# Kernel tuning notes

Measured on AMD Instinct MI355X. Metric: run time of the kernel, lower is better.

The kernel has to match this reference:

```python
"""Two layers of a hybrid decoder trunk with parallel head groups (Hymba-style).

Each layer applies two sandwich-normalised, adaLN-modulated sub-layers:
  1. token mixing: one combined input projection whose columns are split into
     (a) sliding-window GQA with learned per-head attention sinks and partial
         rotary (first quarter of each head dim), window 128, banded blocks;
     (b) a causal multi-scale pooling mixer (trailing means over 2/4/8/16
         positions minus the token, per-group linear map, per-channel scale);
     head-group outputs are concatenated and passed through one output projection.
  2. channel mixing: dense SwiGLU FFN.

Inputs:  x (BATCH, SEQ, D_MODEL) float32, c (BATCH, D_MODEL) float32,
         positions (BATCH, SEQ) int32, plus per-layer parameters stacked on a
         leading DEPTH axis.
Output:  (BATCH, SEQ, D_MODEL) residual stream after DEPTH layers.
"""
import jax, jax.numpy as jnp
from jax import lax
import numpy as np

D_MODEL = 1024
BATCH = 8
SEQ = 8192
DEPTH = 2

MIX_WIDTH = D_MODEL
ATTN_WIDTH = MIX_WIDTH // 2
POOL_WIDTH = MIX_WIDTH - ATTN_WIDTH
HEAD_DIM = 64
N_HEADS = ATTN_WIDTH // HEAD_DIM
N_KV_HEADS = 2
GROUP = N_HEADS // N_KV_HEADS
KV_WIDTH = N_KV_HEADS * HEAD_DIM
WINDOW = 128
BLOCK = 128
ROT_DIM = HEAD_DIM // 4
ROPE_THETA = 500000.0
POOL_WINDOWS = (2, 4, 8, 16)
N_POOL_GROUPS = len(POOL_WINDOWS)
POOL_GROUP_WIDTH = POOL_WIDTH // N_POOL_GROUPS
IN_WIDTH = ATTN_WIDTH + 2 * KV_WIDTH + POOL_WIDTH
D_FF = ((int(np.ceil(8 * D_MODEL / 3)) + 255) // 256) * 256
N_MOD = 6
EPS = 1e-6
NEG_INF = -1e30


def rms_norm(x, g):
    xf = x.astype(jnp.float32)
    y = xf * lax.rsqrt(jnp.mean(xf * xf, axis=-1, keepdims=True) + EPS)
    return (y * g.astype(jnp.float32)).astype(x.dtype)


def partial_rotary(t, positions):
    inv_freq = ROPE_THETA ** (-jnp.arange(0, ROT_DIM, 2, dtype=jnp.float32) / ROT_DIM)
    ang = positions.astype(jnp.float32)[:, :, None] * inv_freq
    cos = jnp.cos(ang)[:, :, None, :]
    sin = jnp.sin(ang)[:, :, None, :]
    tf = t.astype(jnp.float32)
    half = ROT_DIM // 2
    t1, t2, rest = tf[..., :half], tf[..., half:ROT_DIM], tf[..., ROT_DIM:]
    rot = jnp.concatenate([t1 * cos - t2 * sin, t2 * cos + t1 * sin, rest], axis=-1)
    return rot.astype(t.dtype)


def sliding_window_attention_with_sinks(q, k, v, sinks):
    B, S = q.shape[0], q.shape[1]
    nb = S // BLOCK
    qb = q.reshape(B, nb, BLOCK, N_KV_HEADS, GROUP, HEAD_DIM)
    kb = k.reshape(B, nb, BLOCK, N_KV_HEADS, HEAD_DIM)
    vb = v.reshape(B, nb, BLOCK, N_KV_HEADS, HEAD_DIM)
    pad = ((0, 0), (1, 0), (0, 0), (0, 0), (0, 0))
    k_cat = jnp.concatenate([jnp.pad(kb, pad)[:, :-1], kb], axis=2)
    v_cat = jnp.concatenate([jnp.pad(vb, pad)[:, :-1], vb], axis=2)
    scores = jnp.einsum("bnqkgd,bnskd->bnkgqs", qb, k_cat).astype(jnp.float32)
    scores = scores * (HEAD_DIM ** -0.5)
    qi = jnp.arange(BLOCK)[:, None]
    kj = jnp.arange(2 * BLOCK)[None, :]
    diff = qi + BLOCK - kj
    blk = jnp.arange(nb)[:, None, None]
    key_abs = blk * BLOCK + kj[None] - BLOCK
    valid = (diff[None] >= 0) & (diff[None] < WINDOW) & (key_abs >= 0)
    scores = jnp.where(valid[None, :, None, None], scores, NEG_INF)
    sink = jnp.broadcast_to(
        sinks.astype(jnp.float32).reshape(1, 1, N_KV_HEADS, GROUP, 1, 1),
        scores.shape[:-1] + (1,))
    probs = jax.nn.softmax(jnp.concatenate([scores, sink], axis=-1), axis=-1)[..., :-1]
    out = jnp.einsum("bnkgqs,bnskd->bnqkgd", probs.astype(v.dtype), v_cat)
    return out.reshape(B, S, N_HEADS * HEAD_DIM)


def causal_pool_mixer(u, pool_w, pool_scale):
    S = u.shape[1]
    t = jnp.arange(S, dtype=jnp.float32)[None, :, None]
    outs = []
    for gi, w in enumerate(POOL_WINDOWS):
        ug = u[..., gi * POOL_GROUP_WIDTH:(gi + 1) * POOL_GROUP_WIDTH].astype(jnp.float32)
        cs = jnp.pad(jnp.cumsum(ug, axis=1), ((0, 0), (1, 0), (0, 0)))
        upper = cs[:, 1:]
        lower = jnp.pad(cs, ((0, 0), (w - 1, 0), (0, 0)))[:, :S]
        count = jnp.minimum(t + 1.0, float(w))
        pooled = (upper - lower) / count - ug
        outs.append(jnp.einsum("bsc,cd->bsd", pooled.astype(u.dtype), pool_w[gi]))
    return jnp.concatenate(outs, axis=-1) * pool_scale


def setup_inputs(seed: int = 0) -> dict:
    key = jax.random.key(seed)
    ks = jax.random.split(key, 20)
    f32 = jnp.float32
    def nrm(k, shape, scale):
        return jax.random.normal(k, shape, f32) * scale
    x = jax.random.normal(ks[0], (BATCH, SEQ, D_MODEL), f32)
    c = jax.random.normal(ks[1], (BATCH, D_MODEL), f32)
    offsets = jax.random.randint(ks[2], (BATCH, 1), 0, 4096, dtype=jnp.int32)
    positions = (offsets + jnp.arange(SEQ, dtype=jnp.int32)[None, :]).astype(jnp.int32)
    return {
        "x": x,
        "c": c,
        "positions": positions,
        "ada_w": nrm(ks[3], (DEPTH, D_MODEL, N_MOD * D_MODEL), D_MODEL ** -0.5),
        "ada_b": nrm(ks[4], (DEPTH, N_MOD * D_MODEL), 0.02),
        "w_in": nrm(ks[5], (DEPTH, D_MODEL, IN_WIDTH), D_MODEL ** -0.5),
        "b_in": nrm(ks[6], (DEPTH, IN_WIDTH), 0.02),
        "sinks": nrm(ks[7], (DEPTH, N_HEADS), 1.0),
        "pool_w": nrm(ks[8], (DEPTH, N_POOL_GROUPS, POOL_GROUP_WIDTH, POOL_GROUP_WIDTH), POOL_GROUP_WIDTH ** -0.5),
        "pool_scale": 1.0 + nrm(ks[9], (DEPTH, POOL_WIDTH), 0.1),
        "w_out": nrm(ks[10], (DEPTH, MIX_WIDTH, D_MODEL), MIX_WIDTH ** -0.5),
        "w_gate": nrm(ks[11], (DEPTH, D_MODEL, D_FF), D_MODEL ** -0.5),
        "w_up": nrm(ks[12], (DEPTH, D_MODEL, D_FF), D_MODEL ** -0.5),
        "w_down": nrm(ks[13], (DEPTH, D_FF, D_MODEL), D_FF ** -0.5),
        "g_pre_mix": 1.0 + nrm(ks[14], (DEPTH, D_MODEL), 0.02),
        "g_post_mix": 1.0 + nrm(ks[15], (DEPTH, D_MODEL), 0.02),
        "g_pre_ffn": 1.0 + nrm(ks[16], (DEPTH, D_MODEL), 0.02),
        "g_post_ffn": 1.0 + nrm(ks[17], (DEPTH, D_MODEL), 0.02),
    }


def reference(x, c, positions, ada_w, ada_b, w_in, b_in, sinks, pool_w, pool_scale,
              w_out, w_gate, w_up, w_down, g_pre_mix, g_post_mix, g_pre_ffn, g_post_ffn):
    B, S = x.shape[0], x.shape[1]
    c_act = jax.nn.silu(c)
    for l in range(DEPTH):
        mod = c_act @ ada_w[l] + ada_b[l]
        shift_m, scale_m, gate_m, shift_f, scale_f, gate_f = [
            m[:, None, :] for m in jnp.split(mod, N_MOD, axis=-1)]

        h = rms_norm(x, g_pre_mix[l]) * (1.0 + scale_m) + shift_m
        proj = h @ w_in[l] + b_in[l]
        q, k, v, u = jnp.split(
            proj, [ATTN_WIDTH, ATTN_WIDTH + KV_WIDTH, ATTN_WIDTH + 2 * KV_WIDTH], axis=-1)
        q = partial_rotary(q.reshape(B, S, N_HEADS, HEAD_DIM), positions)
        k = partial_rotary(k.reshape(B, S, N_KV_HEADS, HEAD_DIM), positions)
        v = v.reshape(B, S, N_KV_HEADS, HEAD_DIM)
        attn_out = sliding_window_attention_with_sinks(q, k, v, sinks[l])
        pool_out = causal_pool_mixer(u, pool_w[l], pool_scale[l])
        mix = jnp.concatenate([attn_out, pool_out], axis=-1) @ w_out[l]
        x = x + gate_m * rms_norm(mix, g_post_mix[l])

        h = rms_norm(x, g_pre_ffn[l]) * (1.0 + scale_f) + shift_f
        f = (jax.nn.silu(h @ w_gate[l]) * (h @ w_up[l])) @ w_down[l]
        x = x + gate_f * rms_norm(f, g_post_ffn[l])
    return x
```

## Files before the change

### kernel.hip

```cpp
#include <hip/hip_runtime.h>
#include <hip/hip_cooperative_groups.h>
#include <cstdio>
#include <cstdint>
namespace cg = cooperative_groups;
#define LAS __attribute__((address_space(3)))
namespace pg8 {
#define PG8_LAS __attribute__((address_space(3)))
typedef unsigned short bf16_t;
typedef short bf16x8 __attribute__((ext_vector_type(8)));
typedef float f32x4 __attribute__((ext_vector_type(4)));
typedef unsigned u32x4 __attribute__((ext_vector_type(4)));
constexpr int BM = 256, BK = 64, HALF = 128, HTB = HALF * BK * 2  , STAGE_BYTES = 8 * HTB, NXCD = 8, WGM = 8;

__host__ __device__ __forceinline__ int lds_byte(int r, int c) { const int st = (r >> 4) * 2 + (c >> 5), rr = r & 15, cc = c & 31, ob = rr * 64 + cc * 2; return st * 1024 + (ob ^ (((ob >> 9) & 1) << 5)); }
__host__ __device__ __forceinline__ void stage_rc(int b, int& R, int& C) { const int st = b / 1024, sb = b % 1024, swz = sb ^ (((sb >> 9) & 1) << 5); R = (st >> 1) * 16 + swz / 64; C = (st & 1) * 32 + (swz % 64) / 2; }
__host__ __device__ __forceinline__ int perm32(int rho) { const int n = rho >> 4, i = rho & 15; return 8 * (i >> 2) + 4 * n + (i & 3); }

struct Unit { int pm, pn; };
struct Gemm { const bf16_t* A; const bf16_t* Bt; int M, N, K; };

struct StaticOrder {
    int nM, nN, nwg, G, c;
    __host__ __device__ void init(int M, int N, int G_, int c_) { nM = M / BM; nN = N / BM; nwg = nM * nN; G = G_; c = c_; }
    __host__ __device__ bool next(int i, Unit& u) const {
// ... 257 lines not shown
constexpr size_t WS_PROJ = 320 * MiB;
constexpr size_t WS_CONCAT = 480 * MiB;
constexpr size_t WS_ACT = 320 * MiB;
constexpr size_t WS_XA = 672 * MiB;
constexpr size_t WS_XB = 800 * MiB;
constexpr size_t WS_END = 928 * MiB;

constexpr int RING_BYTES = 131072;
constexpr int LDS_BYTES = 147456;

struct Args {
    const float* x; const float* c; const int* pos; const float* ada_w; const float* ada_b; const float* w_in; const float* b_in;
    const float* sinks; const float* pool_w; const float* pool_scale; const float* w_out; const float* w_gate; const float* w_up;
    const float* w_down; const float* g_pre_mix; const float* g_post_mix; const float* g_pre_ffn; const float* g_post_ffn;
    float* out; unsigned char* ws;
};

__device__ __constant__ double c_inv_freq[8] = {1.0, 0.19392274474868576, 0.03760603093086393, 0.007292664737217109,
                                                0.001414213562373095, 0.0002742481756762073, 5.318295896944988e-05, 1.031338537721246e-05};

__device__ __forceinline__ unsigned pk2(float lo, float hi) { return pg8::cvt_pk_bf16(lo, hi); }
__device__ __forceinline__ float bf_lo(unsigned w) { return __uint_as_float(w << 16); }
__device__ __forceinline__ float bf_hi(unsigned w) { return __uint_as_float(w & 0xffff0000u); }
__device__ __forceinline__ float wave_sum(float v) {
#pragma unroll
    for (int o = 1; o < 64; o <<= 1) v += __shfl_xor(v, o);
    return v;
}

namespace pg8 {
struct EpiInProj {
    static constexpr bool PERM = true, AFTER_DRAIN = false;
    bf16_t* O; const float* bias; const float* cs;
    __device__ __forceinline__ void operator()(const f32x4 (&acc)[2][2][4][2], const Unit& u, int wr, int wc, int fr, int fq) const {
        const int row0 = u.pm * BM + wr * 64 + fr; const int colt = u.pn * BM; const int col0 = colt + wc * 32 + 8 * fq;
        f32x4 bv[2][2];
#pragma unroll
        for (int bj = 0; bj < 2; ++bj)
#pragma unroll
            for (int n = 0; n < 2; ++n) bv[bj][n] = *(const f32x4*)(bias + col0 + bj * HALF + 4 * n);
        const bool rot_wave = (colt < 640) && ((wc & 1) == 0);
#pragma unroll
        for (int ai = 0; ai < 2; ++ai)
#pragma unroll
        for (int mh = 0; mh < 2; ++mh) {
            f32x4 cc[2][4];
#pragma unroll
            for (int mm = 0; mm < 2; ++mm)
#pragma unroll
                for (int q = 0; q < 4; ++q) cc[mm][q] = (f32x4){1.f, 1.f, 1.f, 1.f};
            if (rot_wave && fq < 2) {
#pragma unroll
                for (int mm = 0; mm < 2; ++mm) { const float* cr = cs + (size_t)(row0 + ai * HALF + (2 * mh + mm) * 16) * 16;
#pragma unroll
                    for (int q = 0; q < 4; ++q) cc[mm][q] = *(const f32x4*)(cr + 4 * q); }
            }
#pragma unroll
            for (int mm = 0; mm < 2; ++mm) {
                const int m = 2 * mh + mm;
                const int row = row0 + ai * HALF + m * 16;
                bf16_t* rowp = O + (size_t)row * INW + col0;
#pragma unroll
                for (int bj = 0; bj < 2; ++bj) {
                    f32x4 v0 = acc[ai][bj][m][0] + bv[bj][0], v1 = acc[ai][bj][m][1] + bv[bj][1];
                    const int cb = colt + bj * HALF;
                    if (rot_wave && cb < 640) {
                        f32x4 p0, p1;
#pragma unroll
                        for (int e = 0; e < 4; ++e) { p0[e] = __shfl_xor(v0[e], 16); p1[e] = __shfl_xor(v1[e], 16); }
                        if (fq == 0) { v0 = v0 * cc[mm][0] - p0 * cc[mm][2]; v1 = v1 * cc[mm][1] - p1 * cc[mm][3]; }
                        else if (fq == 1) { v0 = v0 * cc[mm][0] + p0 * cc[mm][2]; v1 = v1 * cc[mm][1] + p1 * cc[mm][3]; }
                    }
                    if (cb < 512) { v0 = v0 * 0.125f; v1 = v1 * 0.125f; }
                    u32x4 w; w.x = cvt_pk_bf16(v0[0], v0[1]); w.y = cvt_pk_bf16(v0[2], v0[3]); w.z = cvt_pk_bf16(v1[0], v1[1]); w.w = cvt_pk_bf16(v1[2], v1[3]);
                    *(u32x4*)(rowp + bj * HALF) = w;
                }
            }
        }
    }
};
struct EpiSwiGLU {
    static constexpr bool PERM = true, AFTER_DRAIN = false;
    bf16_t* O;
    __device__ __forceinline__ void operator()(const f32x4 (&acc)[2][2][4][2], const Unit& u, int wr, int wc, int fr, int fq) const {
        typedef float f32x2 __attribute__((ext_vector_type(2)));
        const int row0 = u.pm * BM + wr * 64 + fr; const int col0 = u.pn * HALF + wc * 32 + 8 * fq;
#pragma unroll
        for (int ai = 0; ai < 2; ++ai)
#pragma unroll
            for (int m = 0; m < 4; ++m) {
                bf16_t* rowp = O + (size_t)(row0 + ai * HALF + m * 16) * DFF + col0;
                f32x2 G[4], U[4], t[4], r[4];
#pragma unroll
                for (int n = 0; n < 2; ++n) { G[2 * n] = (f32x2){acc[ai][0][m][n][0], acc[ai][0][m][n][1]}; G[2 * n + 1] = (f32x2){acc[ai][0][m][n][2], acc[ai][0][m][n][3]};
                                              U[2 * n] = (f32x2){acc[ai][1][m][n][0], acc[ai][1][m][n][1]}; U[2 * n + 1] = (f32x2){acc[ai][1][m][n][2], acc[ai][1][m][n][3]}; }
#pragma unroll
                for (int q = 0; q < 4; ++q) { t[q].x = __builtin_amdgcn_exp2f(G[q].x); t[q].y = __builtin_amdgcn_exp2f(G[q].y); }
#pragma unroll
                for (int q = 0; q < 4; ++q) { t[q] = t[q] + 1.0f; r[q] = G[q] * U[q]; }
#pragma unroll
                for (int q = 0; q < 4; ++q) { t[q].x = __builtin_amdgcn_rcpf(t[q].x); t[q].y = __builtin_amdgcn_rcpf(t[q].y); }
#pragma unroll
                for (int q = 0; q < 4; ++q) r[q] = r[q] * t[q];
                u32x4 w; w.x = cvt_pk_bf16(r[0].x, r[0].y); w.y = cvt_pk_bf16(r[1].x, r[1].y); w.z = cvt_pk_bf16(r[2].x, r[2].y); w.w = cvt_pk_bf16(r[3].x, r[3].y);
                *(u32x4*)rowp = w;
            }
    }
};
struct DualOrder {
    StaticOrder so; int c, rounds, hot;
    __device__ bool next(int i, Unit& u) const { if (hot) { if (i >= rounds) return false; u.pm = (c % 8) * 2 + ((c / 8) & 1); u.pn = ((c / 8) >> 1) & 3; return true; } return so.next(i, u); }
    __device__ __forceinline__ void a_ready(const Unit&) const {}
    __device__ __forceinline__ void done(const Unit&) const {}
};
}

__device__ __forceinline__ void transpose_item(const float* W, int K, int N, bf16* WT, int drow0, LAS float* scr, int k0, int n0, int lane, float wscale = 1.0f) {
#pragma unroll
    for (int ih = 0; ih < 32; ih += 16) {
        float tv[16];
#pragma unroll
        for (int i = 0; i < 16; ++i) tv[i] = __builtin_nontemporal_load(W + (size_t)(k0 + 2 * (ih + i) + (lane >> 5)) * N + n0 + (lane & 31));
#pragma unroll
        for (int i = 0; i < 16; ++i) scr[(2 * (ih + i) + (lane >> 5)) * 33 + (lane & 31)] = tv[i] * wscale;
    }
    asm volatile("s_waitcnt lgkmcnt(0)" ::: "memory");
    const int c = lane & 7;
#pragma unroll
    for (int j = 0; j < 4; ++j) { const int n = (lane >> 3) + 8 * j; const LAS float* s = scr + (8 * c) * 33 + n;
        v4u o; o.x = pk2(s[0 * 33], s[1 * 33]); o.y = pk2(s[2 * 33], s[3 * 33]); o.z = pk2(s[4 * 33], s[5 * 33]); o.w = pk2(s[6 * 33], s[7 * 33]);
        *(v4u*)(WT + (size_t)(drow0 + n) * K + k0 + 8 * c) = o; }
    asm volatile("s_waitcnt lgkmcnt(0)" ::: "memory");
}

__device__ __forceinline__ void prologue(const Args& a, LAS unsigned char* lds) {
    int tid_ = threadIdx.x; asm volatile("" : "+v"(tid_)); const int tid = tid_, lane = tid & 63, wave = tid >> 6;
    unsigned char* ws = a.ws;
    __syncthreads();
    {
        LAS float* sc = (LAS float*)lds;
        for (int i = tid; i < NB * DM; i += 512) { const float v = a.c[i]; sc[i] = v / (1.0f + __expf(-v)); }
        __syncthreads();
        float* modp = (float*)(ws + WS_MODP);
        for (int item = blockIdx.x; item < DEPTH * KCH * 12; item += gridDim.x) {
            const int l = item / (KCH * 12), r = item % (KCH * 12), kc = r / 12, cb = r % 12, n = cb * 512 + tid;
            constexpr int KPI = DM / KCH;
            const float* w = a.ada_w + ((size_t)l * DM + kc * KPI) * NMODW + n;
            float acc[8];
#pragma unroll
            for (int b = 0; b < 8; ++b) acc[b] = 0.f;
#pragma unroll 1
            for (int kh = 0; kh < KPI; kh += 16) {
                float wv[16];
#pragma unroll
                for (int k = 0; k < 16; ++k) wv[k] = __builtin_nontemporal_load(w + (size_t)(kh + k) * NMODW);
#pragma unroll
                for (int k = 0; k < 16; ++k) {
                    const LAS float* sp = sc + kc * KPI + kh + k;
#pragma unroll
                    for (int b = 0; b < 8; ++b) acc[b] += sp[b * DM] * wv[k];
                    if ((k & 3) == 3) asm volatile("" ::: "memory");
                }
            }
#pragma unroll
            for (int b = 0; b < 8; ++b) modp[((size_t)(l * KCH + kc) * 8 + b) * NMODW + n] = acc[b];
        }
        __syncthreads();
    }
    {
        float* cs = (float*)(ws + WS_CS);
        for (int idx = blockIdx.x * 512 + tid; idx < T * 8; idx += gridDim.x * 512) {
            const int row = idx >> 3, j = idx & 7;
            const double rev = (double)a.pos[row] * c_inv_freq[j] * 0.15915494309189535;
            const float fr = (float)(rev - floor(rev));
            cs[(size_t)row * 16 + j] = __builtin_amdgcn_cosf(fr);
            cs[(size_t)row * 16 + 8 + j] = __builtin_amdgcn_sinf(fr);
        }
    }
    {
        LAS float* scr = (LAS float*)(lds + wave * 16384);
        const int gw = blockIdx.x * 8 + wave, ngw = gridDim.x * 8;
        constexpr int I_IN = 16 * 40, I_OUT = 16 * 32, I_G = 16 * 88, I_D = 44 * 32, I_P = 4 * 8;
        constexpr int PER_L = I_IN + I_OUT + 2 * I_G + I_D + I_P;
        for (int it = gw; it < DEPTH * PER_L; it += ngw) {
            const int l = it / PER_L; int r = it % PER_L;
            unsigned char* wl = ws + WS_W + (size_t)l * W_LAYER;
            if (r < I_IN) { const int kb = r / 40, nb = r % 40; transpose_item(a.w_in + (size_t)l * DM * INW, DM, INW, (bf16*)(wl + W_IN), 32 * nb, scr, 64 * kb, 32 * nb, lane); continue; } r -= I_IN;
            if (r < I_OUT) { const int kb = r / 32, nb = r % 32; transpose_item(a.w_out + (size_t)l * DM * DM, DM, DM, (bf16*)(wl + W_OUT), 32 * nb, scr, 64 * kb, 32 * nb, lane); continue; } r -= I_OUT;
            if (r < 2 * I_G) { const int up = r >= I_G; if (up) r -= I_G; const int kb = r / 88, nb = r % 88, n0 = 32 * nb;
                transpose_item((up ? a.w_up : a.w_gate) + (size_t)l * DM * DFF, DM, DFF, (bf16*)(wl + W_GU), 256 * (n0 >> 7) + (n0 & 127) + (up ? 128 : 0), scr, 64 * kb, n0, lane, up ? -0.6931471805599453f : -1.4426950408889634f); continue; } r -= 2 * I_G;
            if (r < I_D) { const int kb = r / 32, nb = r % 32; transpose_item(a.w_down + (size_t)l * DFF * DM, DFF, DM, (bf16*)(wl + W_DN), 32 * nb, scr, 64 * kb, 32 * nb, lane); continue; } r -= I_D;
            { const int gi = r / 8, q = r % 8, kb = q / 4, nb = q % 4;
              transpose_item(a.pool_w + ((size_t)l * 4 + gi) * 128 * 128, 128, 128, (bf16*)(wl + W_PW) + (size_t)gi * 128 * 128, 32 * nb, scr, 64 * kb, 32 * nb, lane); }
        }
    }
}

__device__ __forceinline__ float mod_val(const Args& a, int l, int b, int idx, int col) {
    const float* modp = (const float*)(a.ws + WS_MODP);
    const int n = idx * DM + col;
    float s = a.ada_b[l * NMODW + n];
#pragma unroll
    for (int kc = 0; kc < KCH; ++kc) s += modp[((size_t)(l * KCH + kc) * 8 + b) * NMODW + n];
    return s;
}
__device__ __forceinline__ float mod_fin(const Args& a, int l, int b, int idx, int col) {
    return ((const float*)(a.ws + WS_MODF))[((size_t)(l * 8 + b)) * NMODW + idx * DM + col];
}
__device__ __forceinline__ void mod_finalize(const Args& a) {
    float* modf = (float*)(a.ws + WS_MODF);
    for (int i = blockIdx.x * 512 + threadIdx.x; i < DEPTH * 8 * NMODW; i += gridDim.x * 512) {
        const int l = i / (8 * NMODW), r = i % (8 * NMODW), b = r / NMODW, n = r % NMODW;
        modf[i] = mod_val(a, l, b, n / DM, n % DM);
    }
}
__device__ __forceinline__ void unpack8(const v4u w, float (&f)[8]) {
#pragma unroll
    for (int e = 0; e < 4; ++e) { f[2 * e] = bf_lo(w[e]); f[2 * e + 1] = bf_hi(w[e]); }
}
__device__ __forceinline__ v4u pack8(const float (&f)[8]) { return (v4u){pk2(f[0], f[1]), pk2(f[2], f[3]), pk2(f[4], f[5]), pk2(f[6], f[7])}; }
__device__ __forceinline__ void rowwise_phase(const Args& a, LAS unsigned char* lds, bool from_partials, bool has_y, bool has_h, bool xin_bf, int xout_mode,
        const void* xin, const bf16* y, float* xout, bf16* xoutb, bf16* hout,
        int l_y, int gate_idx, const float* g_post, int l_h, int shift_idx, int scale_idx, const float* g_pre) {
    int tid_ = threadIdx.x; asm volatile("" : "+v"(tid_)); const int tid = tid_, lane = tid & 63, wave = tid >> 6;
    LAS float* vec = (LAS float*)lds;
    for (int tile = blockIdx.x; tile < T / 256; tile += gridDim.x) {
        const int b = tile / (SEQ / 256);
        __syncthreads();
        for (int col = tid; col < DM; col += 512) {
            if (from_partials) {
                if (has_y) vec[col] = mod_val(a, l_y, b, gate_idx, col) * g_post[col];
                if (has_h) { vec[DM + col] = g_pre[col] * (1.0f + mod_val(a, l_h, b, scale_idx, col)); vec[2 * DM + col] = mod_val(a, l_h, b, shift_idx, col); }
            } else {
                if (has_y) vec[col] = mod_fin(a, l_y, b, gate_idx, col) * g_post[col];
                if (has_h) { vec[DM + col] = g_pre[col] * (1.0f + mod_fin(a, l_h, b, scale_idx, col)); vec[2 * DM + col] = mod_fin(a, l_h, b, shift_idx, col); }
            }
        }
        __syncthreads();
#pragma unroll 1
        for (int r = wave * 4; r < 256; r += 32) {
            float v[4][2][8]; v4u yv[4][2];
#pragma unroll
            for (int h = 0; h < 4; ++h)
#pragma unroll
                for (int j = 0; j < 2; ++j) { const size_t off = ((size_t)tile * 256 + r + h) * DM + 8 * lane + 512 * j;
                    if (xin_bf) unpack8(__builtin_nontemporal_load((const v4u*)((const bf16*)xin + off)), v[h][j]);
                    else { const f32x4 p0 = __builtin_nontemporal_load((const f32x4*)((const float*)xin + off)), p1 = __builtin_nontemporal_load((const f32x4*)((const float*)xin + off + 4));
                        v[h][j][0] = p0.x; v[h][j][1] = p0.y; v[h][j][2] = p0.z; v[h][j][3] = p0.w; v[h][j][4] = p1.x; v[h][j][5] = p1.y; v[h][j][6] = p1.z; v[h][j][7] = p1.w; }
                    yv[h][j] = has_y ? __builtin_nontemporal_load((const v4u*)(y + off)) : (v4u){0u, 0u, 0u, 0u}; }
            if (has_y) {
                float rstd[4];
#pragma unroll
                for (int h = 0; h < 4; ++h) { float ss = 0.f;
#pragma unroll
                    for (int j = 0; j < 2; ++j) { float yf[8]; unpack8(yv[h][j], yf);
#pragma unroll
                        for (int e = 0; e < 8; ++e) ss += yf[e] * yf[e]; }
                    rstd[h] = __builtin_amdgcn_rsqf(wave_sum(ss) * (1.0f / DM) + EPS); }
#pragma unroll
                for (int j = 0; j < 2; ++j) { const LAS float* gpp = vec + 8 * lane + 512 * j; const f32x4 g0 = *(const LAS f32x4*)gpp, g1 = *(const LAS f32x4*)(gpp + 4);
                    const float gp[8] = {g0.x, g0.y, g0.z, g0.w, g1.x, g1.y, g1.z, g1.w};
#pragma unroll
                    for (int h = 0; h < 4; ++h) { float yf[8]; unpack8(yv[h][j], yf);
#pragma unroll
                        for (int e = 0; e < 8; ++e) v[h][j][e] += gp[e] * (yf[e] * rstd[h]); } }
            }
            if (xout_mode == 1) {
#pragma unroll
                for (int h = 0; h < 4; ++h)
#pragma unroll
                    for (int j = 0; j < 2; ++j) { float* o = xout + ((size_t)tile * 256 + r + h) * DM + 8 * lane + 512 * j;
                        __builtin_nontemporal_store((f32x4){v[h][j][0], v[h][j][1], v[h][j][2], v[h][j][3]}, (f32x4*)o); __builtin_nontemporal_store((f32x4){v[h][j][4], v[h][j][5], v[h][j][6], v[h][j][7]}, (f32x4*)(o + 4)); }
            } else if (xout_mode == 2) {
#pragma unroll
                for (int h = 0; h < 4; ++h)
#pragma unroll
                    for (int j = 0; j < 2; ++j) { const v4u w = pack8(v[h][j]);
                        __builtin_nontemporal_store(w, (v4u*)(xoutb + ((size_t)tile * 256 + r + h) * DM + 8 * lane + 512 * j));
                        unpack8(w, v[h][j]); }
            }
            if (has_h) {
                float rstd[4];
#pragma unroll
                for (int h = 0; h < 4; ++h) { float ss = 0.f;
#pragma unroll
                    for (int j = 0; j < 2; ++j)
#pragma unroll
                        for (int e = 0; e < 8; ++e) ss += v[h][j][e] * v[h][j][e];
                    rstd[h] = __builtin_amdgcn_rsqf(wave_sum(ss) * (1.0f / DM) + EPS); }
#pragma unroll
                for (int j = 0; j < 2; ++j) { const LAS float* gsp = vec + DM + 8 * lane + 512 * j; const LAS float* shp = vec + 2 * DM + 8 * lane + 512 * j;
                    const f32x4 a0 = *(const LAS f32x4*)gsp, a1 = *(const LAS f32x4*)(gsp + 4), b0 = *(const LAS f32x4*)shp, b1 = *(const LAS f32x4*)(shp + 4);
                    const float gs[8] = {a0.x, a0.y, a0.z, a0.w, a1.x, a1.y, a1.z, a1.w}, sh[8] = {b0.x, b0.y, b0.z, b0.w, b1.x, b1.y, b1.z, b1.w};
#pragma unroll
                    for (int h = 0; h < 4; ++h) { float hv[8];
#pragma unroll
                        for (int e = 0; e < 8; ++e) hv[e] = v[h][j][e] * rstd[h] * gs[e] + sh[e];
                        *(v4u*)(hout + ((size_t)tile * 256 + r + h) * DM + 8 * lane + 512 * j) = pack8(hv); } }
            }
        }
    }
}

__device__ __forceinline__ void attn_phase(LAS unsigned char* lds, const bf16* PROJ, bf16* CONCAT, const float* sinks) {
    int tid_ = threadIdx.x; asm volatile("" : "+v"(tid_)); const int tid = tid_, lane = tid & 63, wave = tid >> 6, fr = lane & 15, fq = lane >> 4;
    LAS bf16* Ks = (LAS bf16*)lds;
    LAS bf16* Vt = (LAS bf16*)(lds + 36864);
    v4u kv[4], vv[4];
#define ATT_LOAD_KV(uu) do { const int kh_ = (uu) & 1, n_ = ((uu) >> 1) & 63, b_ = (uu) >> 7; const long rb_ = (long)b_ * SEQ + n_ * 128 - 128; \
        _Pragma("unroll") for (int i = 0; i < 4; ++i) { const int kj = lane + 64 * i; kv[i] = (v4u){0u, 0u, 0u, 0u}; vv[i] = (v4u){0u, 0u, 0u, 0u}; \
            if (n_ > 0 || kj >= 128) { const bf16* p = PROJ + (size_t)(rb_ + kj) * INW + kh_ * 64 + wave * 8; kv[i] = *(const v4u*)(p + 512); vv[i] = *(const v4u*)(p + 640); } } } while (0)
    if ((int)blockIdx.x < NB * 64 * 2) ATT_LOAD_KV((int)blockIdx.x);
    for (int u = blockIdx.x; u < NB * 64 * 2; u += gridDim.x) {
        const int kh = u & 1, n = (u >> 1) & 63, b = u >> 7;
        const int g = wave >> 1, h = kh * 4 + g;
        const size_t qrow0 = (size_t)b * SEQ + n * 128 + (wave & 1) * 64 + fr;
        bf16x8 qf[4][2];
#pragma unroll
        for (int i = 0; i < 4; ++i) { const bf16* qp = PROJ + (qrow0 + 16 * i) * INW + h * 64 + 8 * fq; qf[i][0] = __builtin_nontemporal_load((const bf16x8*)qp); qf[i][1] = __builtin_nontemporal_load((const bf16x8*)(qp + 32)); }
#pragma unroll
        for (int i = 0; i < 4; ++i) { const int kj = lane + 64 * i;
            *(LAS v4u*)(Ks + kj * 72 + wave * 8) = kv[i];
#pragma unroll
            for (int e = 0; e < 4; ++e) { Vt[(wave * 8 + 2 * e) * 272 + kj] = (bf16)(vv[i][e] & 0xffffu); Vt[(wave * 8 + 2 * e + 1) * 272 + kj] = (bf16)(vv[i][e] >> 16); } }
        __syncthreads();
        if (u + (int)gridDim.x < NB * 64 * 2) ATT_LOAD_KV(u + (int)gridDim.x);
        const float sink = sinks[h];
        const int firstblk = (n == 0);
#pragma unroll
        for (int p = 0; p < 2; ++p) {
            const int q16a = (wave & 1) * 4 + 2 * p, kt0 = q16a;
            f32x4 st[2][10];
#pragma unroll
            for (int t = 0; t < 10; ++t) {
                const LAS bf16* kp = Ks + (16 * (kt0 + t) + fr) * 72 + 8 * fq;
                const bf16x8 k0 = *(const LAS bf16x8*)kp, k1 = *(const LAS bf16x8*)(kp + 32);
#pragma unroll
                for (int x = 0; x < 2; ++x) {
                    if (x + 8 - t == 9 || x + 8 - t == -1) { st[x][t] = (f32x4){-1e30f, -1e30f, -1e30f, -1e30f}; continue; }
                    f32x4 acc = (f32x4){0.f, 0.f, 0.f, 0.f};
                    acc = __builtin_amdgcn_mfma_f32_16x16x32_bf16(k0, qf[2 * p + x][0], acc, 0, 0, 0);
                    acc = __builtin_amdgcn_mfma_f32_16x16x32_bf16(k1, qf[2 * p + x][1], acc, 0, 0, 0);
                    st[x][t] = acc;
                }
            }
            float inv[2];
#pragma unroll
            for (int x = 0; x < 2; ++x) {
                float mx = -1e30f;
#pragma unroll
                for (int t = 0; t < 10; ++t) {
                    const int D = x + 8 - t;
                    if (D == 9 || D == -1) continue;
                    const bool tile_off = firstblk && (kt0 + t < 8);
#pragma unroll
                    for (int r = 0; r < 4; ++r) { const int dl = fr - 4 * fq - r;
                        bool valid = !tile_off;
                        if (D == 8) valid = valid && (dl < 0);
                        if (D == 0) valid = valid && (dl >= 0);
                        const float sv = valid ? st[x][t][r] : -1e30f; st[x][t][r] = sv; mx = fmaxf(mx, sv); }
                }
                mx = fmaxf(mx, __shfl_xor(mx, 16)); mx = fmaxf(mx, __shfl_xor(mx, 32)); mx = fmaxf(mx, sink);
                const float mb = mx * LOG2E;
                float lsum = 0.f;
#pragma unroll
                for (int t = 0; t < 10; ++t) {
                    const int D = x + 8 - t;
                    if (D == 9 || D == -1) { st[x][t] = (f32x4){0.f, 0.f, 0.f, 0.f}; continue; }
#pragma unroll
                    for (int r = 0; r < 4; ++r) { const float pe = __builtin_amdgcn_exp2f(st[x][t][r] * LOG2E - mb); st[x][t][r] = pe; lsum += pe; }
                }
                lsum += __shfl_xor(lsum, 16); lsum += __shfl_xor(lsum, 32); lsum += __builtin_amdgcn_exp2f(sink * LOG2E - mb);
                inv[x] = 1.0f / lsum;
            }
            f32x4 ot[2][4];
#pragma unroll
            for (int x = 0; x < 2; ++x)
#pragma unroll
                for (int dt = 0; dt < 4; ++dt) ot[x][dt] = (f32x4){0.f, 0.f, 0.f, 0.f};
#pragma unroll
            for (int s2 = 0; s2 < 5; ++s2) {
                bf16x8 pf[2];
#pragma unroll
                for (int x = 0; x < 2; ++x) { v4u pw; pw.x = pk2(st[x][2 * s2][0], st[x][2 * s2][1]); pw.y = pk2(st[x][2 * s2][2], st[x][2 * s2][3]);
                    pw.z = pk2(st[x][2 * s2 + 1][0], st[x][2 * s2 + 1][1]); pw.w = pk2(st[x][2 * s2 + 1][2], st[x][2 * s2 + 1][3]); pf[x] = __builtin_bit_cast(bf16x8, pw); }
#pragma unroll
                for (int dt = 0; dt < 4; ++dt) {
                    const LAS bf16* vp = Vt + (16 * dt + fr) * 272 + 16 * (kt0 + 2 * s2) + 4 * fq;
                    const v2u lo = *(const LAS v2u*)vp, hi = *(const LAS v2u*)(vp + 16);
                    const bf16x8 vf = __builtin_bit_cast(bf16x8, (v4u){lo.x, lo.y, hi.x, hi.y});
#pragma unroll
                    for (int x = 0; x < 2; ++x) ot[x][dt] = __builtin_amdgcn_mfma_f32_16x16x32_bf16(vf, pf[x], ot[x][dt], 0, 0, 0);
                }
            }
#pragma unroll
            for (int x = 0; x < 2; ++x) {
                LAS bf16* stg = (LAS bf16*)(lds + 71680) + (wave * 2 + x) * (16 * 72);
#pragma unroll
                for (int dt = 0; dt < 4; ++dt) *(LAS v2u*)(stg + fr * 72 + 16 * dt + 4 * fq) = (v2u){pk2(ot[x][dt][0] * inv[x], ot[x][dt][1] * inv[x]), pk2(ot[x][dt][2] * inv[x], ot[x][dt][3] * inv[x])};
                bf16* op = CONCAT + (qrow0 - fr + 16 * (2 * p + x)) * DM + h * 64;
#pragma unroll
                for (int i = 0; i < 2; ++i) { const int row = 8 * i + (lane >> 3), chn = lane & 7;
                    *(v4u*)(op + (size_t)row * DM + chn * 8) = *(const LAS v4u*)(stg + row * 72 + chn * 8); }
            }
        }
        __syncthreads();
    }
#undef ATT_LOAD_KV
}

constexpr int PL_US = 136;
template <int W> __device__ __forceinline__ void pool_load(const bf16* PROJ, int gi, int tt, int lane, v4u (&raw)[8]) {
    const size_t t0 = (size_t)tt * 16; const int s0 = (int)(t0 & (SEQ - 1));
    const int ch = lane & 15, rs = lane >> 4;
#pragma unroll
    for (int i = 0; i < 8; ++i) { const int r = rs + 4 * i;
        raw[i] = (v4u){0u, 0u, 0u, 0u};
        if (4 * i + 3 >= 17 - W) { if (s0 - 16 + r >= 0) raw[i] = *(const v4u*)(PROJ + (t0 - 16 + r) * INW + 768 + gi * 128 + ch * 8); } }
}
typedef short v4i16_t __attribute__((ext_vector_type(4)));
__device__ __forceinline__ v2u lds_tr(const LAS bf16* p) { return __builtin_bit_cast(v2u, __builtin_amdgcn_ds_read_tr16_b64_v4i16((LAS v4i16_t*)p)); }
template <int W> __device__ __forceinline__ void pool_compute(bf16* CONCAT, const LAS bf16* wl, LAS bf16* ust, const float* pscale, int gi, int tt, int lane, const v4u (&raw)[8]) {
    const int fr = lane & 15, fq = lane >> 4;
    const size_t t0 = (size_t)tt * 16; const int s0 = (int)(t0 & (SEQ - 1));
    {
        const int ch = lane & 15, rs = lane >> 4;
#pragma unroll
        for (int i = 0; i < 8; ++i) { const int r = rs + 4 * i; if (4 * i + 3 >= 17 - W) *(LAS v4u*)(ust + r * PL_US + ch * 8) = raw[i]; }
    }
    const int s = s0 + fr;
    const int cnt = (s + 1 < W) ? (s + 1) : W;
    const float invc = 1.0f / (float)cnt;
    bf16x8 band;
    { float bv[8];
#pragma unroll
      for (int j = 0; j < 8; ++j) { const int rel = 8 * fq + j - 16 - fr;
          bv[j] = ((rel > -W && rel <= 0) ? 1.0f : 0.0f) - ((rel == 0) ? (float)cnt : 0.0f); }
      band = __builtin_bit_cast(bf16x8, (v4u){pk2(bv[0], bv[1]), pk2(bv[2], bv[3]), pk2(bv[4], bv[5]), pk2(bv[6], bv[7])}); }
    f32x4 pl[8];
    const LAS bf16* trp = ust + (8 * fq + ((lane & 15) >> 2)) * PL_US + 4 * (lane & 3);
#pragma unroll
    for (int a = 0; a < 8; ++a) {
        const v2u lo = lds_tr(trp + 16 * a), hi = lds_tr(trp + 4 * PL_US + 16 * a);
        const bf16x8 ua = __builtin_bit_cast(bf16x8, (v4u){lo.x, lo.y, hi.x, hi.y});
        pl[a] = __builtin_amdgcn_mfma_f32_16x16x32_bf16(ua, band, (f32x4){0.f, 0.f, 0.f, 0.f}, 0, 0, 0);
    }
    bf16x8 pf[4];
#pragma unroll
    for (int ks = 0; ks < 4; ++ks)
        pf[ks] = __builtin_bit_cast(bf16x8, (v4u){pk2(pl[2 * ks][0] * invc, pl[2 * ks][1] * invc), pk2(pl[2 * ks][2] * invc, pl[2 * ks][3] * invc),
                                                  pk2(pl[2 * ks + 1][0] * invc, pl[2 * ks + 1][1] * invc), pk2(pl[2 * ks + 1][2] * invc, pl[2 * ks + 1][3] * invc)});
#pragma unroll
    for (int nt = 0; nt < 8; ++nt) {
        f32x4 acc = (f32x4){0.f, 0.f, 0.f, 0.f};
        const LAS bf16* wp = wl + (16 * nt + fr) * PL_US + 4 * fq;
#pragma unroll
        for (int ks = 0; ks < 4; ++ks) { const v2u lo = *(const LAS v2u*)(wp + 32 * ks), hi = *(const LAS v2u*)(wp + 32 * ks + 16);
            acc = __builtin_amdgcn_mfma_f32_16x16x32_bf16(__builtin_bit_cast(bf16x8, (v4u){lo.x, lo.y, hi.x, hi.y}), pf[ks], acc, 0, 0, 0); }
        const int d = gi * 128 + 16 * nt + 4 * fq;
        const f32x4 sc = *(const f32x4*)(pscale + d);
        *(LAS v2u*)(ust + fr * PL_US + 16 * nt + 4 * fq) = (v2u){pk2(acc[0] * sc.x, acc[1] * sc.y), pk2(acc[2] * sc.z, acc[3] * sc.w)};
    }
#pragma unroll
    for (int i = 0; i < 4; ++i) { const int row = 4 * i + (lane >> 4), chn = lane & 15;
        const v4u w = *(const LAS v4u*)(ust + row * PL_US + chn * 8);
        *(v4u*)(CONCAT + (t0 + row) * DM + 512 + gi * 128 + chn * 8) = w; }
}
template <int W> __device__ __forceinline__ void pool_group(const bf16* PROJ, bf16* CONCAT, const LAS bf16* wl, LAS bf16* ust, const float* pscale, int gi, int gw, int ngw, int lane) {
    v4u ra[8], rb[8];
    {
        const int ch = lane & 15, rs = lane >> 4;
#pragma unroll
        for (int i = 0; i < 8; ++i) if (!(4 * i + 3 >= 17 - W)) *(LAS v4u*)(ust + (rs + 4 * i) * PL_US + ch * 8) = (v4u){0u, 0u, 0u, 0u};
    }
    int tt = gw;
    if (tt < T / 16) pool_load<W>(PROJ, gi, tt, lane, ra);
    while (tt < T / 16) {
        const int tn = tt + ngw;
        if (tn < T / 16) pool_load<W>(PROJ, gi, tn, lane, rb);
        pool_compute<W>(CONCAT, wl, ust, pscale, gi, tt, lane, ra);
        tt = tn;
        if (tt >= T / 16) break;
        const int tn2 = tt + ngw;
        if (tn2 < T / 16) pool_load<W>(PROJ, gi, tn2, lane, ra);
        pool_compute<W>(CONCAT, wl, ust, pscale, gi, tt, lane, rb);
        tt = tn2;
    }
}
__device__ __forceinline__ void pool_phase(LAS unsigned char* lds, const bf16* PROJ, bf16* CONCAT, const bf16* PWT, const float* pscale) {
    int tid_ = threadIdx.x; asm volatile("" : "+v"(tid_)); const int tid = tid_, lane = tid & 63, wave = tid >> 6;
    LAS bf16* wl = (LAS bf16*)lds;
    LAS bf16* ust = (LAS bf16*)(lds + 36864 + wave * 8704);
    const bool quad = (gridDim.x & 3) == 0;
    const int gw = quad ? (int)(blockIdx.x >> 2) * 8 + wave : (int)blockIdx.x * 8 + wave, ngw = quad ? (int)(gridDim.x >> 2) * 8 : (int)gridDim.x * 8;
#pragma unroll 1
    for (int g = 0; g < (quad ? 1 : 4); ++g) {
        const int gi = quad ? (int)(blockIdx.x & 3) : g;
        __syncthreads();
        { const int row = tid >> 2, q = tid & 3; const bf16* src = PWT + ((size_t)gi * 128 + row) * 128 + q * 32;
#pragma unroll
          for (int e = 0; e < 4; ++e) *(LAS v4u*)(wl + row * PL_US + q * 32 + e * 8) = *(const v4u*)(src + e * 8); }
        __syncthreads();
        if (gi == 0) pool_group<2>(PROJ, CONCAT, wl, ust, pscale, gi, gw, ngw, lane);
        else if (gi == 1) pool_group<4>(PROJ, CONCAT, wl, ust, pscale, gi, gw, ngw, lane);
        else if (gi == 2) pool_group<8>(PROJ, CONCAT, wl, ust, pscale, gi, gw, ngw, lane);
        else pool_group<16>(PROJ, CONCAT, wl, ust, pscale, gi, gw, ngw, lane);
    }
    __syncthreads();
}

#ifndef REP_P
#define REP_P 1
#endif
#ifndef REP_G
#define REP_G 1
#endif
#ifndef REP_R
#define REP_R 1
#endif
#ifndef REP_G
#define REP_G 1
#endif
#ifndef REP_IN
#define REP_IN REP_G
#endif
#ifndef REP_GU
#define REP_GU REP_G
#endif
#ifndef REP_DN
#define REP_DN REP_G
#endif
#ifndef REP_PL
#define REP_PL 1
#endif
#ifndef REP_A
#define REP_A 1
#endif
__global__ void __launch_bounds__(512, 2) fwd_kernel(Args a) {
    extern __shared__ __attribute__((aligned(16))) unsigned char lds_raw[];
    cg::grid_group grid = cg::this_grid();
    LAS unsigned char* lds = (LAS unsigned char*)lds_raw;
    unsigned char* ws = a.ws;
    bf16* H = (bf16*)(ws + WS_H); bf16* MIX = (bf16*)(ws + WS_MIX); bf16* PROJ = (bf16*)(ws + WS_PROJ);
    bf16* CONCAT = (bf16*)(ws + WS_CONCAT); bf16* ACT = (bf16*)(ws + WS_ACT);
    const float* cs = (const float*)(ws + WS_CS); bf16* XA = (bf16*)(ws + WS_XA); bf16* XB = (bf16*)(ws + WS_XB);
    volatile LAS unsigned* MISC = (volatile LAS unsigned*)(lds + RING_BYTES + 64);
    if (threadIdx.x == 0) { MISC[0] = 0u; MISC[1] = 0u; }
    __syncthreads();
    XcdBarrier bar = xcd_barrier_post((unsigned*)ws, MISC);
#define SEAM() xcd_barrier(bar)

    for (int rep = 0; rep < REP_P; ++rep) prologue(a, lds);
    if (a.ws == nullptr) grid.sync();
    SEAM();
    for (int rep = 0; rep < REP_R; ++rep) rowwise_phase(a, lds, true, false, true, false, 2, a.x, nullptr, nullptr, XB, H, 0, 0, nullptr, 0, 0, 1, a.g_pre_mix);
    mod_finalize(a);
    SEAM();
#pragma unroll 1
    for (int l = 0; l < DEPTH; ++l) {
        unsigned char* wl = ws + WS_W + (size_t)l * W_LAYER;
        for (int rep = 0; rep < REP_IN; ++rep) {
            pg8::Gemm g{H, (const bf16*)(wl + W_IN), T, INW, DM}; pg8::StaticOrder S; S.init(T, INW, gridDim.x, blockIdx.x);
            pg8::EpiInProj E{PROJ, a.b_in + l * INW, cs};
            pg8::gemm_phase<pg8::EpiInProj, pg8::StaticOrder, true, true>(lds, g, S, E);
        }
        SEAM();
        for (int rep = 0; rep < REP_A; ++rep) attn_phase(lds, PROJ, CONCAT, a.sinks + l * 8);
        for (int rep = 0; rep < REP_PL; ++rep) pool_phase(lds, PROJ, CONCAT, (const bf16*)(wl + W_PW), a.pool_scale + l * 512);
        SEAM();
        for (int rep = 0; rep < REP_G; ++rep) {
            pg8::Gemm g{CONCAT, (const bf16*)(wl + W_OUT), T, DM, DM}; pg8::StaticOrder S; S.init(T, DM, gridDim.x, blockIdx.x);
            pg8::EpiBf16<0> E{MIX, DM, nullptr, 0, 0, 1.f};
            pg8::gemm_phase<pg8::EpiBf16<0>, pg8::StaticOrder, true, true>(lds, g, S, E);
        }
        SEAM();
        for (int rep = 0; rep < REP_R; ++rep) rowwise_phase(a, lds, false, true, true, true, 2, XB, MIX, nullptr, XA, H, l, 2, a.g_post_mix + l * DM, l, 3, 4, a.g_pre_ffn + l * DM);
        SEAM();
#if defined(PROBE_HOT)
#pragma unroll 1
        for (int rep = 0; rep < 2; ++rep) {
            pg8::Gemm g{H, (const bf16*)(wl + W_GU), T, 2 * DFF, rep == 0 ? PROBE_HOT_K : DM}; pg8::DualOrder S; S.so.init(T, 2 * DFF, gridDim.x, blockIdx.x); S.c = blockIdx.x; S.rounds = 22; S.hot = (rep == 0);
            pg8::EpiSwiGLU E{rep == 0 ? MIX : ACT};
            pg8::gemm_phase<pg8::EpiSwiGLU, pg8::DualOrder, true, true>(lds, g, S, E);
            if (rep == 0) SEAM();
        }
#else
        for (int rep = 0; rep < REP_GU; ++rep) {
            pg8::Gemm g{H, (const bf16*)(wl + W_GU), T, 2 * DFF, DM}; pg8::StaticOrder S; S.init(T, 2 * DFF, gridDim.x, blockIdx.x);
            pg8::EpiSwiGLU E{ACT};
            pg8::gemm_phase<pg8::EpiSwiGLU, pg8::StaticOrder, true, true>(lds, g, S, E);
        }
#endif
        SEAM();
        for (int rep = 0; rep < REP_DN; ++rep) {
            pg8::Gemm g{ACT, (const bf16*)(wl + W_DN), T, DM, DFF}; pg8::StaticOrder S; S.init(T, DM, gridDim.x, blockIdx.x);
            pg8::EpiBf16<0> E{MIX, DM, nullptr, 0, 0, 1.f};
            pg8::gemm_phase<pg8::EpiBf16<0>, pg8::StaticOrder, true, true>(lds, g, S, E);
        }
        SEAM();
        const bool more = (l + 1 < DEPTH);
        for (int rep = 0; rep < REP_R; ++rep) rowwise_phase(a, lds, false, true, more, true, more ? 2 : 1, XA, MIX, a.out, XB, H, l, 5, a.g_post_ffn + l * DM, l + 1, 0, 1, a.g_pre_mix + (more ? (l + 1) * DM : 0));
        if (more) SEAM();
    }
}

extern "C" void kernel_launch(void* const* d_in, const int* in_sizes, int n_in, void* d_out, int out_size, void* d_ws, size_t ws_size, hipStream_t stream) {
    static int grid_blocks = 0;
    if (grid_blocks == 0) {
        if (n_in != 18 || out_size != T * DM || ws_size < WS_END) { fprintf(stderr, "kernel_launch: unexpected shapes (n_in %d, out %d, ws %zu)\n", n_in, out_size, ws_size); grid_blocks = -1; return; }
        int dev = 0, cus = 0, per_cu = 0;
        hipGetDevice(&dev);
        hipDeviceGetAttribute(&cus, hipDeviceAttributeMultiprocessorCount, dev);
        if (hipFuncSetAttribute((const void*)fwd_kernel, hipFuncAttributeMaxDynamicSharedMemorySize, LDS_BYTES) != hipSuccess) { fprintf(stderr, "kernel_launch: hipFuncSetAttribute failed\n"); grid_blocks = -1; return; }
        if (hipOccupancyMaxActiveBlocksPerMultiprocessor(&per_cu, (const void*)fwd_kernel, 512, LDS_BYTES) != hipSuccess || per_cu < 1) { fprintf(stderr, "kernel_launch: occupancy query gave %d\n", per_cu); per_cu = 1; }
        (void)hipGetLastError();
        grid_blocks = cus * per_cu;
    }
    if (grid_blocks < 0) return;
    if (hipMemsetAsync(d_ws, 0, 65536, stream) != hipSuccess) { fprintf(stderr, "kernel_launch: memset failed\n"); return; }
    Args a{};
    a.x = (const float*)d_in[0]; a.c = (const float*)d_in[1]; a.pos = (const int*)d_in[2]; a.ada_w = (const float*)d_in[3]; a.ada_b = (const float*)d_in[4];
    a.w_in = (const float*)d_in[5]; a.b_in = (const float*)d_in[6]; a.sinks = (const float*)d_in[7]; a.pool_w = (const float*)d_in[8]; a.pool_scale = (const float*)d_in[9];
    a.w_out = (const float*)d_in[10]; a.w_gate = (const float*)d_in[11]; a.w_up = (const float*)d_in[12]; a.w_down = (const float*)d_in[13];
    a.g_pre_mix = (const float*)d_in[14]; a.g_post_mix = (const float*)d_in[15]; a.g_pre_ffn = (const float*)d_in[16]; a.g_post_ffn = (const float*)d_in[17];
    a.out = (float*)d_out; a.ws = (unsigned char*)d_ws;
    void* args[] = {&a};
    hipError_t e = hipLaunchCooperativeKernel((const void*)fwd_kernel, dim3(grid_blocks), dim3(512), args, LDS_BYTES, stream);
    if (e != hipSuccess) fprintf(stderr, "cooperative launch failed: %s (grid %d)\n", hipGetErrorString(e), grid_blocks);
}
```

Before: 3.224 ms.

## Store V row-major and read with LDS transpose; prefetch Q and K fragments

Replaces the scalar transposed V store into LDS with vectorized row-major stores and uses ds_read_tr16_b64 to produce the transposed MFMA operand. Q fragments for the next work unit are prefetched across the loop, and K fragments are software-pipelined one tile ahead. This aims to remove many 16-bit LDS writes and expose more latency hiding, at the cost of higher register pressure that could reduce occupancy or cause spills.

```diff
diff --git a/kernel.hip b/kernel.hip
--- a/kernel.hip
+++ b/kernel.hip
@@ -583,27 +583,29 @@
     }
 }
 
+typedef short v4i16a_t __attribute__((ext_vector_type(4)));
+__device__ __forceinline__ v2u lds_tr_a(const LAS bf16* p) { return __builtin_bit_cast(v2u, __builtin_amdgcn_ds_read_tr16_b64_v4i16((LAS v4i16a_t*)p)); }
 __device__ __forceinline__ void attn_phase(LAS unsigned char* lds, const bf16* PROJ, bf16* CONCAT, const float* sinks) {
     int tid_ = threadIdx.x; asm volatile("" : "+v"(tid_)); const int tid = tid_, lane = tid & 63, wave = tid >> 6, fr = lane & 15, fq = lane >> 4;
     LAS bf16* Ks = (LAS bf16*)lds;
-    LAS bf16* Vt = (LAS bf16*)(lds + 36864);
+    LAS bf16* Vs = (LAS bf16*)(lds + 36864);
     v4u kv[4], vv[4];
 #define ATT_LOAD_KV(uu) do { const int kh_ = (uu) & 1, n_ = ((uu) >> 1) & 63, b_ = (uu) >> 7; const long rb_ = (long)b_ * SEQ + n_ * 128 - 128; \
         _Pragma("unroll") for (int i = 0; i < 4; ++i) { const int kj = lane + 64 * i; kv[i] = (v4u){0u, 0u, 0u, 0u}; vv[i] = (v4u){0u, 0u, 0u, 0u}; \
             if (n_ > 0 || kj >= 128) { const bf16* p = PROJ + (size_t)(rb_ + kj) * INW + kh_ * 64 + wave * 8; kv[i] = *(const v4u*)(p + 512); vv[i] = *(const v4u*)(p + 640); } } } while (0)
-    if ((int)blockIdx.x < NB * 64 * 2) ATT_LOAD_KV((int)blockIdx.x);
+    bf16x8 qf[4][2];
+#define ATT_LOAD_Q(uu) do { const int kh_ = (uu) & 1, n_ = ((uu) >> 1) & 63, b_ = (uu) >> 7; const size_t qr_ = (size_t)b_ * SEQ + n_ * 128 + (wave & 1) * 64 + fr; \
+        _Pragma("unroll") for (int i = 0; i < 4; ++i) { const bf16* qp = PROJ + (qr_ + 16 * i) * INW + (kh_ * 4 + (wave >> 1)) * 64 + 8 * fq; \
+            qf[i][0] = __builtin_nontemporal_load((const bf16x8*)qp); qf[i][1] = __builtin_nontemporal_load((const bf16x8*)(qp + 32)); } } while (0)
+    if ((int)blockIdx.x < NB * 64 * 2) { ATT_LOAD_KV((int)blockIdx.x); ATT_LOAD_Q((int)blockIdx.x); }
     for (int u = blockIdx.x; u < NB * 64 * 2; u += gridDim.x) {
         const int kh = u & 1, n = (u >> 1) & 63, b = u >> 7;
         const int g = wave >> 1, h = kh * 4 + g;
         const size_t qrow0 = (size_t)b * SEQ + n * 128 + (wave & 1) * 64 + fr;
-        bf16x8 qf[4][2];
-#pragma unroll
-        for (int i = 0; i < 4; ++i) { const bf16* qp = PROJ + (qrow0 + 16 * i) * INW + h * 64 + 8 * fq; qf[i][0] = __builtin_nontemporal_load((const bf16x8*)qp); qf[i][1] = __builtin_nontemporal_load((const bf16x8*)(qp + 32)); }
 #pragma unroll
         for (int i = 0; i < 4; ++i) { const int kj = lane + 64 * i;
             *(LAS v4u*)(Ks + kj * 72 + wave * 8) = kv[i];
-#pragma unroll
-            for (int e = 0; e < 4; ++e) { Vt[(wave * 8 + 2 * e) * 272 + kj] = (bf16)(vv[i][e] & 0xffffu); Vt[(wave * 8 + 2 * e + 1) * 272 + kj] = (bf16)(vv[i][e] >> 16); } }
+            *(LAS v4u*)(Vs + kj * 72 + wave * 8) = vv[i]; }
         __syncthreads();
         if (u + (int)gridDim.x < NB * 64 * 2) ATT_LOAD_KV(u + (int)gridDim.x);
         const float sink = sinks[h];
@@ -612,19 +614,23 @@
         for (int p = 0; p < 2; ++p) {
             const int q16a = (wave & 1) * 4 + 2 * p, kt0 = q16a;
             f32x4 st[2][10];
+            bf16x8 kfr[10][2];
+            const LAS bf16* kp0 = Ks + (16 * kt0 + fr) * 72 + 8 * fq;
+#define ATT_LDK(t) do { kfr[t][0] = *(const LAS bf16x8*)(kp0 + (t) * 16 * 72); kfr[t][1] = *(const LAS bf16x8*)(kp0 + (t) * 16 * 72 + 32); } while (0)
+            ATT_LDK(0);
 #pragma unroll
             for (int t = 0; t < 10; ++t) {
-                const LAS bf16* kp = Ks + (16 * (kt0 + t) + fr) * 72 + 8 * fq;
-                const bf16x8 k0 = *(const LAS bf16x8*)kp, k1 = *(const LAS bf16x8*)(kp + 32);
+                if (t + 1 < 10) ATT_LDK(t + 1);
 #pragma unroll
                 for (int x = 0; x < 2; ++x) {
                     if (x + 8 - t == 9 || x + 8 - t == -1) { st[x][t] = (f32x4){-1e30f, -1e30f, -1e30f, -1e30f}; continue; }
                     f32x4 acc = (f32x4){0.f, 0.f, 0.f, 0.f};
-                    acc = __builtin_amdgcn_mfma_f32_16x16x32_bf16(k0, qf[2 * p + x][0], acc, 0, 0, 0);
-                    acc = __builtin_amdgcn_mfma_f32_16x16x32_bf16(k1, qf[2 * p + x][1], acc, 0, 0, 0);
+                    acc = __builtin_amdgcn_mfma_f32_16x16x32_bf16(kfr[t][0], qf[2 * p + x][0], acc, 0, 0, 0);
+                    acc = __builtin_amdgcn_mfma_f32_16x16x32_bf16(kfr[t][1], qf[2 * p + x][1], acc, 0, 0, 0);
                     st[x][t] = acc;
                 }
             }
+#undef ATT_LDK
             float inv[2];
 #pragma unroll
             for (int x = 0; x < 2; ++x) {
@@ -659,24 +665,27 @@
             for (int x = 0; x < 2; ++x)
 #pragma unroll
                 for (int dt = 0; dt < 4; ++dt) ot[x][dt] = (f32x4){0.f, 0.f, 0.f, 0.f};
+            const LAS bf16* vp0 = Vs + (16 * kt0 + 4 * fq + (fr >> 2)) * 72 + 4 * (fr & 3);
+            v2u vlo[5][4], vhi[5][4];
+#define ATT_LDV(s) do { _Pragma("unroll") for (int dt = 0; dt < 4; ++dt) { vlo[s][dt] = lds_tr_a(vp0 + (s) * 32 * 72 + 16 * dt); vhi[s][dt] = lds_tr_a(vp0 + (s) * 32 * 72 + 16 * 72 + 16 * dt); } } while (0)
 #pragma unroll
             for (int s2 = 0; s2 < 5; ++s2) {
+                ATT_LDV(s2);
                 bf16x8 pf[2];
 #pragma unroll
                 for (int x = 0; x < 2; ++x) { v4u pw; pw.x = pk2(st[x][2 * s2][0], st[x][2 * s2][1]); pw.y = pk2(st[x][2 * s2][2], st[x][2 * s2][3]);
                     pw.z = pk2(st[x][2 * s2 + 1][0], st[x][2 * s2 + 1][1]); pw.w = pk2(st[x][2 * s2 + 1][2], st[x][2 * s2 + 1][3]); pf[x] = __builtin_bit_cast(bf16x8, pw); }
 #pragma unroll
                 for (int dt = 0; dt < 4; ++dt) {
-                    const LAS bf16* vp = Vt + (16 * dt + fr) * 272 + 16 * (kt0 + 2 * s2) + 4 * fq;
-                    const v2u lo = *(const LAS v2u*)vp, hi = *(const LAS v2u*)(vp + 16);
-                    const bf16x8 vf = __builtin_bit_cast(bf16x8, (v4u){lo.x, lo.y, hi.x, hi.y});
+                    const bf16x8 vf = __builtin_bit_cast(bf16x8, (v4u){vlo[s2][dt].x, vlo[s2][dt].y, vhi[s2][dt].x, vhi[s2][dt].y});
 #pragma unroll
                     for (int x = 0; x < 2; ++x) ot[x][dt] = __builtin_amdgcn_mfma_f32_16x16x32_bf16(vf, pf[x], ot[x][dt], 0, 0, 0);
                 }
             }
+#undef ATT_LDV
 #pragma unroll
             for (int x = 0; x < 2; ++x) {
-                LAS bf16* stg = (LAS bf16*)(lds + 71680) + (wave * 2 + x) * (16 * 72);
+                LAS bf16* stg = (LAS bf16*)(lds + 73728) + (wave * 2 + x) * (16 * 72);
 #pragma unroll
                 for (int dt = 0; dt < 4; ++dt) *(LAS v2u*)(stg + fr * 72 + 16 * dt + 4 * fq) = (v2u){pk2(ot[x][dt][0] * inv[x], ot[x][dt][1] * inv[x]), pk2(ot[x][dt][2] * inv[x], ot[x][dt][3] * inv[x])};
                 bf16* op = CONCAT + (qrow0 - fr + 16 * (2 * p + x)) * DM + h * 64;
@@ -685,9 +694,11 @@
                     *(v4u*)(op + (size_t)row * DM + chn * 8) = *(const LAS v4u*)(stg + row * 72 + chn * 8); }
             }
         }
+        if (u + (int)gridDim.x < NB * 64 * 2) ATT_LOAD_Q(u + (int)gridDim.x);
         __syncthreads();
     }
 #undef ATT_LOAD_KV
+#undef ATT_LOAD_Q
 }
 
 constexpr int PL_US = 136;
```

Measured after the change: 3.222 ms. No clear change (-0.0%).
